# Kernel optimization log

Hardware: AMD Instinct MI355X
Metric: run time of the kernel (lower is better)

Reference implementation:

```python
"""Bidirectional hybrid encoder layer (Hymba-style parallel head groups).

Each layer: one RMSNorm feeds one combined input projection whose columns are
partitioned between two head groups: (A) differential attention with a shared
T5 relative-position bias, and (B) a bidirectional Griffin RG-LRU block (centred
width-4 depthwise conv, forward + backward RG-LRU scans with separate gate/decay
parameters, GeLU output gate). Group outputs are concatenated and passed through
one output projection and a residual add, followed by a pre-normed SwiGLU FFN
with its own residual add. A final RMSNorm closes the trunk.

Inputs:  x (BATCH, SEQ, D_MODEL) float32 plus parameters (see setup_inputs).
Output:  (BATCH, SEQ, D_MODEL).
"""
import math
import jax, jax.numpy as jnp
from jax import lax

D_MODEL = 1024
BATCH = 8
SEQ = 4096
DEPTH = 1

D_ATTN = D_MODEL // 2
D_LRU = D_MODEL - D_ATTN
DIFF_HEAD_DIM = 64
N_DIFF_HEADS = D_ATTN // (2 * DIFF_HEAD_DIM)
DIFF_V_DIM = 2 * DIFF_HEAD_DIM
Q_BLOCK = 128
NUM_BUCKETS = 32
MAX_DISTANCE = 128
LRU_BLOCKS = 8
LRU_BLOCK_DIM = D_LRU // LRU_BLOCKS
CONV_WIDTH = 4
LRU_C = 8.0
D_FF = int(math.ceil(D_MODEL * 8 / 3 / 256) * 256)
D_IN = 3 * D_ATTN + 2 * D_LRU
NORM_EPS = 1e-6


def rms_norm(x, g):
    xf = x.astype(jnp.float32)
    y = xf * lax.rsqrt(jnp.mean(xf * xf, axis=-1, keepdims=True) + NORM_EPS)
    return (y * g.astype(jnp.float32)).astype(x.dtype)


def t5_bucket(rel):
    """Bidirectional T5 bucket of relative distance rel = key_pos - query_pos."""
    half = NUM_BUCKETS // 2
    ret = jnp.where(rel > 0, half, 0)
    n = jnp.abs(rel)
    max_exact = half // 2
    nf = jnp.maximum(n, 1).astype(jnp.float32)
    large = max_exact + (jnp.log(nf / max_exact) / math.log(MAX_DISTANCE / max_exact)
                         * (half - max_exact)).astype(jnp.int32)
    large = jnp.minimum(large, half - 1)
    return ret + jnp.where(n < max_exact, n, large)


def diff_attention(q, k, v, lam, rel_bias, subln_g, lambda_init):
    """q,k: (B,S,D_ATTN) -> heads (H,2,d); v: (B,S,D_ATTN) -> (H,2d). Returns (B,S,D_ATTN)."""
    B, S, _ = q.shape
    H, Dh, Dv = N_DIFF_HEADS, DIFF_HEAD_DIM, DIFF_V_DIM
    nb = S // Q_BLOCK
    q = q.reshape(B, S, H, 2, Dh)
    k = k.reshape(B, S, H, 2, Dh)
    v = v.reshape(B, S, H, Dv).transpose(0, 2, 1, 3)
    k1 = k[:, :, :, 0].transpose(0, 2, 1, 3)
    k2 = k[:, :, :, 1].transpose(0, 2, 1, 3)
    q1b = q[:, :, :, 0].transpose(0, 2, 1, 3).reshape(B, H, nb, Q_BLOCK, Dh).transpose(2, 0, 1, 3, 4)
    q2b = q[:, :, :, 1].transpose(0, 2, 1, 3).reshape(B, H, nb, Q_BLOCK, Dh).transpose(2, 0, 1, 3, 4)
    starts = jnp.arange(nb, dtype=jnp.int32) * Q_BLOCK
    key_pos = jnp.arange(S, dtype=jnp.int32)
    scale = 1.0 / math.sqrt(Dh)
    table = rel_bias.astype(jnp.float32)

    def one_block(args):
        q1_blk, q2_blk, start = args
        q_pos = start + jnp.arange(Q_BLOCK, dtype=jnp.int32)
        bucket = t5_bucket(key_pos[None, :] - q_pos[:, None])
        bias = table[bucket].transpose(2, 0, 1)[None]
        s1 = jnp.einsum('bhqd,bhkd->bhqk', q1_blk, k1).astype(jnp.float32) * scale + bias
        s2 = jnp.einsum('bhqd,bhkd->bhqk', q2_blk, k2).astype(jnp.float32) * scale + bias
        attn = jax.nn.softmax(s1, axis=-1) - lam * jax.nn.softmax(s2, axis=-1)
        return jnp.einsum('bhqk,bhkd->bhqd', attn.astype(v.dtype), v)

    o = lax.map(one_block, (q1b, q2b, starts))
    o = o.transpose(1, 0, 3, 2, 4).reshape(B, S, H, Dv)
    o = rms_norm(o, subln_g) * (1.0 - lambda_init)
    return o.reshape(B, S, H * Dv)


def block_diag_linear(x, w, b):
    """x: (B,S,D_LRU); w: (LRU_BLOCKS, bd, bd); b: (D_LRU,)."""
    B, S, _ = x.shape
    xb = x.reshape(B, S, LRU_BLOCKS, LRU_BLOCK_DIM)
    return jnp.einsum('bsnd,nde->bsne', xb, w).reshape(B, S, D_LRU) + b


def centred_depthwise_conv(x, w, b):
    """Width-4 centred depthwise conv over positions (offsets -2..+1). w: (4, D_LRU)."""
    S = x.shape[1]
    xp = jnp.pad(x, ((0, 0), (CONV_WIDTH // 2, CONV_WIDTH - 1 - CONV_WIDTH // 2), (0, 0)))
    out = sum(xp[:, t:t + S] * w[t] for t in range(CONV_WIDTH))
    return out + b


def rglru_direction(xc, w_r, b_r, w_i, b_i, lam, reverse):
    """One RG-LRU scan over positions. xc: (B,S,D_LRU) float32."""
    r = jax.nn.sigmoid(block_diag_linear(xc, w_r, b_r))
    i = jax.nn.sigmoid(block_diag_linear(xc, w_i, b_i))
    log_a = -LRU_C * r * jax.nn.softplus(-lam)
    a = jnp.exp(log_a)
    u = jnp.sqrt(-jnp.expm1(2.0 * log_a)) * (i * xc)

    def combine(left, right):
        a1, b1 = left
        a2, b2 = right
        return a1 * a2, a2 * b1 + b2

    _, h = lax.associative_scan(combine, (a, u), reverse=reverse, axis=1)
    return h


def bidirectional_rglru_group(xr, gr, conv_w, conv_b, w_rg, b_rg, w_ig, b_ig, lru_lambda):
    xf = xr.astype(jnp.float32)
    xc = centred_depthwise_conv(xf, conv_w.astype(jnp.float32), conv_b.astype(jnp.float32))
    h_fwd = rglru_direction(xc, w_rg[0].astype(jnp.float32), b_rg[0].astype(jnp.float32),
                            w_ig[0].astype(jnp.float32), b_ig[0].astype(jnp.float32),
                            lru_lambda[0].astype(jnp.float32), reverse=False)
    h_bwd = rglru_direction(xc, w_rg[1].astype(jnp.float32), b_rg[1].astype(jnp.float32),
                            w_ig[1].astype(jnp.float32), b_ig[1].astype(jnp.float32),
                            lru_lambda[1].astype(jnp.float32), reverse=True)
    y = jax.nn.gelu(gr.astype(jnp.float32)) * (h_fwd + h_bwd)
    return y.astype(xr.dtype)


def setup_inputs(seed: int = 0) -> dict:
    key = jax.random.key(seed)
    ks = jax.random.split(key, 24)
    f32 = jnp.float32

    def nrm(k, shape, scale):
        return jax.random.normal(k, shape, f32) * scale

    def gain(k, shape):
        return 1.0 + 0.05 * jax.random.normal(k, shape, f32)

    u = jax.random.uniform(ks[13], (DEPTH, 2, D_LRU), f32, 0.9, 0.999)
    a0 = u ** (1.0 / LRU_C)
    lru_lambda = jnp.log(a0) - jnp.log1p(-a0)
    return {
        "x": jax.random.normal(ks[0], (BATCH, SEQ, D_MODEL), f32),
        "attn_norm_g": gain(ks[1], (DEPTH, D_MODEL)),
        "w_in": nrm(ks[2], (DEPTH, D_MODEL, D_IN), D_MODEL ** -0.5),
        "lambda_q1": nrm(ks[3], (DEPTH, DIFF_HEAD_DIM), 0.1),
        "lambda_k1": nrm(ks[4], (DEPTH, DIFF_HEAD_DIM), 0.1),
        "lambda_q2": nrm(ks[5], (DEPTH, DIFF_HEAD_DIM), 0.1),
        "lambda_k2": nrm(ks[6], (DEPTH, DIFF_HEAD_DIM), 0.1),
        "subln_g": gain(ks[7], (DEPTH, DIFF_V_DIM)),
        "rel_bias": nrm(ks[8], (NUM_BUCKETS, N_DIFF_HEADS), 0.5),
        "conv_w": nrm(ks[9], (DEPTH, CONV_WIDTH, D_LRU), CONV_WIDTH ** -0.5),
        "conv_b": nrm(ks[10], (DEPTH, D_LRU), 0.01),
        "w_rg": nrm(ks[11], (DEPTH, 2, LRU_BLOCKS, LRU_BLOCK_DIM, LRU_BLOCK_DIM), LRU_BLOCK_DIM ** -0.5),
        "b_rg": nrm(ks[12], (DEPTH, 2, D_LRU), 0.01),
        "w_ig": nrm(ks[14], (DEPTH, 2, LRU_BLOCKS, LRU_BLOCK_DIM, LRU_BLOCK_DIM), LRU_BLOCK_DIM ** -0.5),
        "b_ig": nrm(ks[15], (DEPTH, 2, D_LRU), 0.01),
        "lru_lambda": lru_lambda,
        "w_out": nrm(ks[16], (DEPTH, D_MODEL, D_MODEL), D_MODEL ** -0.5),
        "ffn_norm_g": gain(ks[17], (DEPTH, D_MODEL)),
        "w_gate": nrm(ks[18], (DEPTH, D_MODEL, D_FF), D_MODEL ** -0.5),
        "w_up": nrm(ks[19], (DEPTH, D_MODEL, D_FF), D_MODEL ** -0.5),
        "w_down": nrm(ks[20], (DEPTH, D_FF, D_MODEL), D_FF ** -0.5),
        "final_norm_g": gain(ks[21], (D_MODEL,)),
    }


def reference(x, attn_norm_g, w_in, lambda_q1, lambda_k1, lambda_q2, lambda_k2, subln_g,
              rel_bias, conv_w, conv_b, w_rg, b_rg, w_ig, b_ig, lru_lambda, w_out,
              ffn_norm_g, w_gate, w_up, w_down, final_norm_g):
    h = x
    for l in range(DEPTH):
        lambda_init = 0.8 - 0.6 * math.exp(-0.3 * l)
        n = rms_norm(h, attn_norm_g[l])
        proj = jnp.einsum('bsd,de->bse', n, w_in[l])
        q, k, v, xr, gr = jnp.split(
            proj, [D_ATTN, 2 * D_ATTN, 3 * D_ATTN, 3 * D_ATTN + D_LRU], axis=-1)
        lam = (jnp.exp(jnp.sum(lambda_q1[l].astype(jnp.float32) * lambda_k1[l].astype(jnp.float32)))
               - jnp.exp(jnp.sum(lambda_q2[l].astype(jnp.float32) * lambda_k2[l].astype(jnp.float32)))
               + lambda_init)
        y_attn = diff_attention(q, k, v, lam, rel_bias, subln_g[l], lambda_init)
        y_lru = bidirectional_rglru_group(xr, gr, conv_w[l], conv_b[l], w_rg[l], b_rg[l],
                                          w_ig[l], b_ig[l], lru_lambda[l])
        mixed = jnp.concatenate([y_attn, y_lru], axis=-1)
        h = h + jnp.einsum('bse,ed->bsd', mixed, w_out[l])
        n2 = rms_norm(h, ffn_norm_g[l])
        g = jnp.einsum('bsd,df->bsf', n2, w_gate[l])
        up = jnp.einsum('bsd,df->bsf', n2, w_up[l])
        h = h + jnp.einsum('bsf,fd->bsd', jax.nn.silu(g) * up, w_down[l])
    return rms_norm(h, final_norm_g)
```

## Files before the change

kernel.hip:

```cpp
#include <hip/hip_runtime.h>
#include <hip/hip_cooperative_groups.h>
#include <cstdio>
#include <cstdint>
#include <cmath>
#define STAGE 4
namespace pg8 {
#define PG8_LAS __attribute__((address_space(3)))
typedef unsigned short bf16_t;
typedef short bf16x8 __attribute__((ext_vector_type(8)));
typedef float f32x4 __attribute__((ext_vector_type(4)));
typedef unsigned u32x4 __attribute__((ext_vector_type(4)));
constexpr int BM = 256, BK = 64, HALF = 128, HTB = HALF * BK * 2  , STAGE_BYTES = 8 * HTB, NXCD = 8, WGM = 8;

__host__ __device__ __forceinline__ int lds_byte(int r, int c) { const int st = (r >> 4) * 2 + (c >> 5), rr = r & 15, cc = c & 31, ob = rr * 64 + cc * 2; return st * 1024 + (ob ^ (((ob >> 9) & 1) << 5)); }
__host__ __device__ __forceinline__ void stage_rc(int b, int& R, int& C) { const int st = b / 1024, sb = b % 1024, swz = sb ^ (((sb >> 9) & 1) << 5); R = (st >> 1) * 16 + swz / 64; C = (st & 1) * 32 + (swz % 64) / 2; }
__host__ __device__ __forceinline__ int perm32(int rho) { const int n = rho >> 4, i = rho & 15; return 8 * (i >> 2) + 4 * n + (i & 3); }

struct Unit { int pm, pn; };
struct Gemm { const bf16_t* A; const bf16_t* Bt; int M, N, K; };

struct StaticOrder {
    int nM, nN, nwg, G, c;
    __host__ __device__ void init(int M, int N, int G_, int c_) { nM = M / BM; nN = N / BM; nwg = nM * nN; G = G_; c = c_; }
    __host__ __device__ bool next(int i, Unit& u) const {
// ... 278 lines not shown
#define XB_TMO      128
#define XB_XCNT(j)  (256  + 64 * (j))
#define XB_XSUB(j)  (1280 + 64 * (j))
#define XB_XGEN(j)  (2304 + 64 * (j))
#define XB_TOP      3328
#define XB_TOPGEN   3392
#define XCD_BAR_WORDS 3456
#define XB_SPIN_CAP (1u << 18)

__device__ __forceinline__ unsigned xb_ld(unsigned* p)              { return __hip_atomic_load(p, __ATOMIC_RELAXED, __HIP_MEMORY_SCOPE_AGENT); }
__device__ __forceinline__ unsigned xb_add(unsigned* p, unsigned v) { return __hip_atomic_fetch_add(p, v, __ATOMIC_RELAXED, __HIP_MEMORY_SCOPE_AGENT); }
__device__ __forceinline__ unsigned xb_xcc_id() { return (unsigned)__builtin_amdgcn_s_getreg((3 << 11) | 20) & 0xFu; }
#define XB_SPIN(cond, bar) do { unsigned _sp = 0; while (cond) { __builtin_amdgcn_s_sleep(1); \
    if ((++_sp & 255u) == 0u) { if (xb_ld(&(bar)[XB_TMO])) break; if (_sp > XB_SPIN_CAP) { atomicAdd(&(bar)[XB_TMO], 1u); break; } } } } while (0)

struct XcdBarrier {
    unsigned* bar; unsigned x;
    volatile LAS unsigned* st;
};

__device__ __forceinline__ XcdBarrier xcd_barrier_post(unsigned* bar, volatile LAS unsigned* st) {
    XcdBarrier b; b.bar = bar; b.x = xb_xcc_id(); b.st = st;
    if (threadIdx.x == 0) st[2] = xb_add(&bar[XB_XCNT(b.x)], 1u);
    return b;
}
__device__ __forceinline__ void xcd_barrier_complete(unsigned* bar, unsigned x, unsigned& nloc, unsigned& nx) {
    const unsigned G = gridDim.x * gridDim.y * gridDim.z;
    unsigned sum, cnt, mine, sp = 0u;
    for (;;) {
        sum = 0u; cnt = 0u; mine = 0u;
#pragma unroll
        for (unsigned j = 0; j < 16; ++j) { const unsigned c = xb_ld(&bar[XB_XCNT(j)]); sum += c; cnt += (c > 0u) ? 1u : 0u; mine = (j == x) ? c : mine; }
        if (sum == G) break;
        __builtin_amdgcn_s_sleep(1);
        if ((++sp & 255u) == 0u) { if (xb_ld(&bar[XB_TMO])) break; if (sp > XB_SPIN_CAP) { atomicAdd(&bar[XB_TMO], 1u); break; } }
    }
    nloc = mine > 0u ? mine : 1u; nx = cnt > 0u ? cnt : 1u;
}

__device__ __forceinline__ void xcd_barrier(const XcdBarrier& b) {
    asm volatile("s_waitcnt vmcnt(0)" ::: "memory");
    __syncthreads();
    if (threadIdx.x == 0) {
        unsigned* bar = b.bar;
        __builtin_amdgcn_s_waitcnt(0);
        unsigned nloc = b.st[0], nx = b.st[1];
        if (nloc == 0u) { xcd_barrier_complete(bar, b.x, nloc, nx); b.st[0] = nloc; b.st[1] = nx; }
        const unsigned old = xb_add(&bar[XB_XSUB(b.x)], 1u);
        const unsigned gen = old / nloc;
        if (old + 1u == (gen + 1u) * nloc) {
            __builtin_amdgcn_fence(__ATOMIC_RELEASE, "agent");
            asm volatile("s_waitcnt vmcnt(0)" ::: "memory");
            const unsigned og = xb_add(&bar[XB_TOP], 1u);
            const unsigned tg = og / nx;
            if (og + 1u == (tg + 1u) * nx) xb_add(&bar[XB_TOPGEN], 1u);
            else XB_SPIN(xb_ld(&bar[XB_TOPGEN]) == tg, bar);
            __builtin_amdgcn_fence(__ATOMIC_ACQUIRE, "agent");
            xb_add(&bar[XB_XGEN(b.x)], 1u);
            asm volatile("s_waitcnt vmcnt(0)" ::: "memory");
        } else {
            XB_SPIN(xb_ld(&bar[XB_XGEN(b.x)]) == gen, bar);
            __builtin_amdgcn_fence(__ATOMIC_ACQUIRE, "agent");
            asm volatile("s_waitcnt vmcnt(0)" ::: "memory");
        }
    }
    __syncthreads();
}

}
namespace mk {
#define LAS __attribute__((address_space(3)))
typedef unsigned short bf16_t;
typedef short bf16x8 __attribute__((ext_vector_type(8)));
typedef short s16x4 __attribute__((ext_vector_type(4)));
typedef float f32x4 __attribute__((ext_vector_type(4)));
typedef float f32x16 __attribute__((ext_vector_type(16)));
typedef unsigned u32x4 __attribute__((ext_vector_type(4)));
typedef unsigned u32x2 __attribute__((ext_vector_type(2)));
constexpr int NB = 8, S = 4096, D = 1024, M = NB * S, NH = 4, DFF = 2816, DIN = 2560, NWAVES = 8;
constexpr float EPS = 1e-6f, LOG2E = 1.4426950408889634f;
constexpr float QSCALE = 0.125f * LOG2E;
constexpr size_t MiB = 1u << 20;
constexpr size_t WS_WIN = 1 * MiB, WS_WOUT = 6 * MiB, WS_WGU = 8 * MiB, WS_WDN = 19 * MiB, WS_RSS1 = 25 * MiB, WS_RSS2 = 27 * MiB;
constexpr size_t WS_XN = 32 * MiB, WS_Q = 96 * MiB, WS_KT = 128 * MiB, WS_VT = 160 * MiB, WS_XR = 192 * MiB, WS_GR = 224 * MiB, WS_HF = 256 * MiB, WS_MIXED = 320 * MiB, WS_ACT = 96 * MiB, WS_END = 384 * MiB;
static_assert(WS_ACT + (size_t)M * DFF * 2 <= WS_MIXED, "act overlays Q..HF only");
constexpr int RING_BYTES = 131072, LDS_MISC = 131072, LDS_BYTES = 147456;

__device__ __forceinline__ unsigned cvt_pk_bf16(float lo, float hi) { return pg8::cvt_pk_bf16(lo, hi); }
__device__ __forceinline__ float bf2f(unsigned short b) { return __uint_as_float(((unsigned)b) << 16); }
__device__ __forceinline__ float wave_sum(float v) {
#pragma unroll
    for (int o = 1; o < 64; o <<= 1) v += __shfl_xor(v, o);
    return v;
}
__device__ __forceinline__ float fast_sigmoid(float x) { return __builtin_amdgcn_rcpf(1.0f + __builtin_amdgcn_exp2f(-LOG2E * x)); }

template <int MAP  >
__device__ __forceinline__ void p0_transpose_item(const float* W, int K, int N, bf16_t* WT, const float* gk, LAS float* scr, int item, int lane) {
    const int nblk = N / 32, kb = item / nblk, nb = item % nblk, k0 = 64 * kb, n0 = 32 * nb;
#pragma unroll
    for (int i = 0; i < 32; ++i) { const int kk = 2 * i + (lane >> 5); float v = W[(size_t)(k0 + kk) * N + n0 + (lane & 31)]; if (gk) v *= gk[k0 + kk]; scr[kk * 33 + (lane & 31)] = v; }
    asm volatile("s_waitcnt lgkmcnt(0)" ::: "memory");
    const int c = lane & 7;
#pragma unroll
    for (int j = 0; j < 4; ++j) { const int n = (lane >> 3) + 8 * j; const LAS float* s = scr + (8 * c) * 33 + n;
        u32x4 o; o.x = cvt_pk_bf16(s[0 * 33], s[1 * 33]); o.y = cvt_pk_bf16(s[2 * 33], s[3 * 33]); o.z = cvt_pk_bf16(s[4 * 33], s[5 * 33]); o.w = cvt_pk_bf16(s[6 * 33], s[7 * 33]);
        const int f = n0 + n; const int drow = (MAP == 0) ? f : (256 * (f >> 7) + (f & 127) + (MAP == 2 ? 128 : 0));
        *(u32x4*)(WT + (size_t)drow * K + k0 + 8 * c) = o; }
    asm volatile("s_waitcnt lgkmcnt(0)" ::: "memory");
}
template <int NR>
__device__ __forceinline__ void rms_rows_to_bf16(const float* xrow, const float* g, bf16_t* orow, int lane) {
    const f32x4* gr = (const f32x4*)g + lane;
    f32x4 v[NR][4]; float s[NR];
#pragma unroll
    for (int q = 0; q < NR; ++q) { const f32x4* xr = (const f32x4*)(xrow + (size_t)q * D) + lane;
#pragma unroll
        for (int j = 0; j < 4; ++j) v[q][j] = __builtin_nontemporal_load(xr + 64 * j); }
#pragma unroll
    for (int q = 0; q < NR; ++q) { float a = 0.f;
#pragma unroll
        for (int j = 0; j < 4; ++j) a += (v[q][j][0] * v[q][j][0] + v[q][j][1] * v[q][j][1]) + (v[q][j][2] * v[q][j][2] + v[q][j][3] * v[q][j][3]);
        s[q] = a; }
#pragma unroll
    for (int o = 1; o < 64; o <<= 1)
#pragma unroll
        for (int q = 0; q < NR; ++q) s[q] += __shfl_xor(s[q], o);
    f32x4 gg[4];
#pragma unroll
    for (int j = 0; j < 4; ++j) gg[j] = gr[64 * j];
#pragma unroll
    for (int q = 0; q < NR; ++q) { const float rstd = 1.0f / sqrtf(s[q] * (1.f / D) + EPS); u32x2* o8 = (u32x2*)(orow + (size_t)q * D) + lane;
#pragma unroll
        for (int j = 0; j < 4; ++j) { u32x2 w; w.x = cvt_pk_bf16(v[q][j][0] * rstd * gg[j][0], v[q][j][1] * rstd * gg[j][1]); w.y = cvt_pk_bf16(v[q][j][2] * rstd * gg[j][2], v[q][j][3] * rstd * gg[j][3]); o8[64 * j] = w; } }
}

namespace att {
constexpr int NT = S / 64, SLOT = 16384, LDS_K = 0, LDS_V = 3 * SLOT, LDS_OST = 4 * SLOT, LDS_X = 0;
constexpr int LDS_WSF = LDS_MISC, LDS_BIAS = LDS_MISC + 2048, LDS_TOT = LDS_MISC + 3072, LDS_CW = LDS_MISC + 5120, LDS_BIAS2 = LDS_MISC + 8704;
constexpr int THR = 8;
typedef LAS const char* lds_cptr;
typedef short v4i16_t __attribute__((ext_vector_type(4)));
__device__ __forceinline__ int crow(int r, int hi) { return (r & 3) + 8 * (r >> 2) + 4 * hi; }
__device__ __forceinline__ void glds16(const void* gsrc, unsigned lds_dst) { unsigned keep;
    asm volatile("s_mov_b32 %0, m0\n\ts_mov_b32 m0, %2\n\ts_nop 0\n\tglobal_load_lds_dwordx4 %1, off\n\ts_mov_b32 m0, %0" : "=&s"(keep) : "v"(gsrc), "s"(lds_dst) : "memory"); }
__device__ __forceinline__ s16x4 vtr(lds_cptr p) { return __builtin_bit_cast(s16x4, __builtin_amdgcn_ds_read_tr16_b64_v4i16((LAS v4i16_t*)p)); }
#define ATT_MX3(a, b, c) __builtin_fmaxf(__builtin_fmaxf((a), (b)), (c))
__device__ __forceinline__ float rowmax(const f32x16& p0, const f32x16& p1) {
    float a = ATT_MX3(p0[0], p0[1], p1[0]), b = ATT_MX3(p0[2], p0[3], p1[1]); a = ATT_MX3(a, p1[2], p1[3]);
#pragma unroll
    for (int r = 4; r < 16; r += 4) { a = ATT_MX3(a, p0[r], p0[r + 1]); b = ATT_MX3(b, p0[r + 2], p0[r + 3]); a = ATT_MX3(a, p1[r], p1[r + 1]); b = ATT_MX3(b, p1[r + 2], p1[r + 3]); }
    float m = __builtin_fmaxf(a, b); auto rr = __builtin_amdgcn_permlane32_swap(__float_as_uint(m), __float_as_uint(m), false, false);
    return __builtin_fmaxf(__uint_as_float(rr[0]), __uint_as_float(rr[1]));
}
#define ATT_WAIT_BAR(N) asm volatile("s_waitcnt vmcnt(" #N ") lgkmcnt(0)\n\ts_barrier" ::: "memory")
#define ATT_MFMA(a, b, c) __builtin_amdgcn_mfma_f32_32x32x16_bf16(a, b, c, 0, 0, 0)

template <bool FIRST>
__device__ __forceinline__ void tile_h1(int t, lds_cptr kp, const bf16x8 (&qr)[4], f32x16 (&o)[4], u32x4 (&pw)[4], float& mhat, float& l_reg,
                                        LAS float* wsf, const LAS float* btab, int qrow, int qw0, float c_left, float c_right, int r32, int hi) {
    const int relmin = 64 * t - qw0 - 31, relmax = 64 * t + 63 - qw0;
    const bool band = !(relmax <= -91 || relmin >= 91);
    const float cb = band ? 0.f : (relmin >= 91 ? c_right : c_left);
    f32x16 p0, p1;
    const f32x16 z16 = (f32x16){0.f, 0.f, 0.f, 0.f, 0.f, 0.f, 0.f, 0.f, 0.f, 0.f, 0.f, 0.f, 0.f, 0.f, 0.f, 0.f};
#pragma unroll
    for (int d0 = 0; d0 < 4; ++d0) {
// ... 150 lines not shown
      l_reg += sacc;
#pragma unroll
      for (int g = 0; g < 16; ++g) pw[g >> 2][g & 3] = cvt_pk_bf16(ATT_F(sb0, sb1, 2 * g), ATT_F(sb0, sb1, 2 * g + 1));
      const lds_cptr vp_ = vp0 + vprev;
#pragma unroll
      for (int ks = 0; ks < 4; ++ks)
#pragma unroll
          for (int db = 0; db < 4; ++db) { const s16x4 lo = vtr(vp_ + db * 4096 + ks * 1024), h4 = vtr(vp_ + db * 4096 + ks * 1024 + 512);
              const bf16x8 vf = (bf16x8){lo[0], lo[1], lo[2], lo[3], h4[0], h4[1], h4[2], h4[3]}; o[db] = ATT_MFMA(__builtin_bit_cast(bf16x8, pw[ks]), vf, o[db]); } }
#undef ATT_STEP
#undef ATT_RESC
#undef ATT_DECIDE2
#undef ATT_MAXP
#undef ATT_BIAS
#undef ATT_EX2
#undef ATT_EX3
#undef ATT_EX
#undef ATT_GBF
#undef ATT_GA
#undef ATT_VRD
#undef ATT_KRD
#undef ATT_F
#undef ATT_PIN
#undef ATT_SB
    { auto rr = __builtin_amdgcn_permlane32_swap(__float_as_uint(l_reg), __float_as_uint(l_reg), false, false); l_reg = __uint_as_float(rr[0]) + __uint_as_float(rr[1]); }
    const float scale_q = (mp == 0 ? 1.0f : lam) * __builtin_amdgcn_rcpf(l_reg);
    if (hi == 0) wsf[r32] = scale_q;
    asm volatile("s_waitcnt lgkmcnt(0)" ::: "memory");
    float sc[16];
#pragma unroll
    for (int r = 0; r < 16; ++r) sc[r] = wsf[crow(r, hi)];
    asm volatile("s_waitcnt lgkmcnt(0)\n\ts_barrier" ::: "memory");
    LAS float* X = (LAS float*)(lds + LDS_X) + wq * 4096 + lane;
    if (mp == 1) {
#pragma unroll
        for (int db = 0; db < 4; ++db)
#pragma unroll
            for (int r = 0; r < 16; ++r) X[(db * 16 + r) * 64] = o[db][r] * sc[r];
    }
    asm volatile("s_waitcnt lgkmcnt(0)\n\ts_barrier" ::: "memory");
    if (mp == 0) {
        float ss[16];
#pragma unroll
        for (int r = 0; r < 16; ++r) ss[r] = 0.f;
#pragma unroll
        for (int db = 0; db < 4; ++db)
#pragma unroll
            for (int r = 0; r < 16; ++r) { const float d = o[db][r] * sc[r] - X[(db * 16 + r) * 64]; o[db][r] = d; ss[r] += d * d; }
#pragma unroll
        for (int r = 0; r < 16; ++r) {
#pragma unroll
            for (int x = 1; x < 32; x <<= 1) ss[r] += __shfl_xor(ss[r], x);
            ss[r] = __builtin_amdgcn_rsqf(ss[r] * (1.0f / 128.0f) + EPS) * 0.8f;
        }
        LAS bf16_t* stg = (LAS bf16_t*)(lds + LDS_OST) + wq * 4096;
#pragma unroll
        for (int db = 0; db < 4; ++db) { const float g = subln_g[db * 32 + r32];
#pragma unroll
            for (int r = 0; r < 16; ++r) { const unsigned w = cvt_pk_bf16(o[db][r] * ss[r] * g, 0.f); stg[crow(r, hi) * 128 + db * 32 + r32] = (bf16_t)(w & 0xffffu); } }
        asm volatile("s_waitcnt lgkmcnt(0)" ::: "memory");
        bf16_t* Ow = MIXED + (rowbase + qw0) * 1024 + h * 128;
#pragma unroll
        for (int i = 0; i < 8; ++i) { const int row = i * 4 + (lane >> 4), ch = lane & 15; const u32x4 v = *(const LAS u32x4*)(stg + row * 128 + ch * 8); *(u32x4*)(Ow + (size_t)row * 1024 + ch * 8) = v; }
    }
    asm volatile("s_waitcnt vmcnt(0) lgkmcnt(0)\n\ts_barrier" ::: "memory");
#undef ATT_DMA_TILE
#undef ATT_ROT
}
}

namespace lru {
template <int N> __device__ __forceinline__ float dpp_shr(float v, float ident) {
    return __int_as_float(__builtin_amdgcn_update_dpp(__float_as_int(ident), __float_as_int(v), 0x110 + N, 0xF, 0xF, false));
}
#define LRU_MFMA16(a, b, c) __builtin_amdgcn_mfma_f32_16x16x32_bf16(a, b, c, 0, 0, 0)
__device__ __forceinline__ void lru_rows(bf16x8 (&rowv)[2][7], __amdgpu_buffer_rsrc_t xsrd, int dir, int Pb, int ch0) {
#pragma unroll
    for (int k = 0; k < 7; ++k) {
        const int tt = dir ? (S - Pb - k) : (Pb - 2 + k);
#pragma unroll
        for (int ks = 0; ks < 2; ++ks) rowv[ks][k] = __builtin_bit_cast(bf16x8, __builtin_amdgcn_raw_buffer_load_b128(xsrd, (tt * 512 + ch0 + 32 * ks) * 2, 0, 0));
    }
}
__device__ __forceinline__ void lru_item(int b, int cg, const bf16_t* XR, const bf16_t* GR, float* HF, bf16_t* MIXED, LAS unsigned char* lds,
                                         const float* conv_w, const float* conv_b, const float* w_rg, const float* b_rg, const float* w_ig, const float* b_ig, const float* lru_lambda) {
    const int tid = threadIdx.x, lane = tid & 63, p = lane & 15, g = lane >> 4; const int wid = __builtin_amdgcn_readfirstlane(tid >> 6);
    const int n = cg >> 2, e16 = cg & 3, c0 = n * 64 + e16 * 16;
    const size_t rowbase = (size_t)b * S;
    const __amdgpu_buffer_rsrc_t XRb = __builtin_amdgcn_make_buffer_rsrc((void*)(XR + rowbase * 512), (short)0, S * 512 * 2, 0x00020000); const int ch0 = n * 64 + 8 * g;
    LAS float* tot = (LAS float*)(lds + att::LDS_TOT);
    bf16x8 idf;
#pragma unroll
    for (int j = 0; j < 8; ++j) idf[j] = ((8 * g + j) == (16 * (e16 & 1) + p)) ? (short)0x3f80 : (short)0;
    int par = 0;
    LAS float* cwl = (LAS float*)(lds + att::LDS_CW);
    if (tid < 320) { const int j = tid >> 6, c = tid & 63; cwl[tid] = (j < 4) ? conv_w[j * 512 + n * 64 + c] : conv_b[n * 64 + c]; }
    __syncthreads();
    for (int dir = 0; dir < 2; ++dir) {
        bf16x8 wrf[2], wif[2];
#pragma unroll
        for (int ks = 0; ks < 2; ++ks) {
            unsigned wr_[4], wi_[4];
#pragma unroll
            for (int j2 = 0; j2 < 4; ++j2) { const int d = 32 * ks + 8 * g + 2 * j2; const size_t i0 = ((size_t)((dir * 8 + n) * 64 + d)) * 64 + e16 * 16 + p;
                wr_[j2] = cvt_pk_bf16(w_rg[i0], w_rg[i0 + 64]); wi_[j2] = cvt_pk_bf16(w_ig[i0], w_ig[i0 + 64]); }
            wrf[ks] = __builtin_bit_cast(bf16x8, (u32x4){wr_[0], wr_[1], wr_[2], wr_[3]}); wif[ks] = __builtin_bit_cast(bf16x8, (u32x4){wi_[0], wi_[1], wi_[2], wi_[3]});
        }
        float br[4], bi[4], sp8[4], carry[4];
#pragma unroll
        for (int r = 0; r < 4; ++r) { const int c = dir * 512 + c0 + 4 * g + r; br[r] = b_rg[c] * -LOG2E; bi[r] = b_ig[c] * -LOG2E; const float lm = lru_lambda[c]; sp8[r] = 8.0f * LOG2E * ((-lm > 20.0f) ? -lm : log1pf(expf(-lm)));     carry[r] = 0.f; }
        LAS u32x4* lst = (LAS u32x4*)lds + tid;
        lst[0 * 512] = __builtin_bit_cast(u32x4, wrf[0]); lst[1 * 512] = __builtin_bit_cast(u32x4, wrf[1]); lst[2 * 512] = __builtin_bit_cast(u32x4, wif[0]); lst[3 * 512] = __builtin_bit_cast(u32x4, wif[1]);
        lst[4 * 512] = __builtin_bit_cast(u32x4, (f32x4){br[0], br[1], br[2], br[3]}); lst[5 * 512] = __builtin_bit_cast(u32x4, (f32x4){bi[0], bi[1], bi[2], bi[3]}); lst[6 * 512] = __builtin_bit_cast(u32x4, (f32x4){sp8[0], sp8[1], sp8[2], sp8[3]}); lst[7 * 512] = __builtin_bit_cast(u32x4, idf);
        for (int sc = 0; sc < 8; ++sc) {
            const int P0 = sc * 512 + wid * 64, Pb = P0 + 4 * p;
            f32x4 ar[4], ai[4], ax[4];
            {
                bf16x8 rowv[2][7];
                lru_rows(rowv, XRb, dir, Pb, ch0);
                int zoff = 0; asm volatile("" : "+v"(zoff));
                const LAS float* cwi = cwl + zoff;
                const LAS u32x4* lsi = (const LAS u32x4*)lds + tid + zoff;
                const bf16x8 wrf0 = __builtin_bit_cast(bf16x8, lsi[0 * 512]), wrf1 = __builtin_bit_cast(bf16x8, lsi[1 * 512]), wif0 = __builtin_bit_cast(bf16x8, lsi[2 * 512]), wif1 = __builtin_bit_cast(bf16x8, lsi[3 * 512]), idf_ = __builtin_bit_cast(bf16x8, lsi[7 * 512]);
                u32x4 xfu[4][2];
#pragma unroll
                for (int ks = 0; ks < 2; ++ks) {
#pragma unroll
                    for (int eh = 0; eh < 2; ++eh) {
                        const int cl4 = 32 * ks + 8 * g + 4 * eh;
                        f32x4 wj[4];
#pragma unroll
                        for (int j = 0; j < 4; ++j) wj[j] = *(const LAS f32x4*)(cwi + (dir ? 3 - j : j) * 64 + cl4);
                        const f32x4 bb = *(const LAS f32x4*)(cwi + 256 + cl4);
                        f32x4 xr[7];
#pragma unroll
                        for (int k = 0; k < 7; ++k) { const u32x4 rw = __builtin_bit_cast(u32x4, rowv[ks][k]); const unsigned d0 = rw[2 * eh], d1 = rw[2 * eh + 1];
                            xr[k] = (f32x4){__uint_as_float(d0 << 16), __uint_as_float(d0 & 0xffff0000u), __uint_as_float(d1 << 16), __uint_as_float(d1 & 0xffff0000u)}; }
#pragma unroll
                        for (int i = 0; i < 4; ++i) {
                            f32x4 a4 = bb;
#pragma unroll
                            for (int j = 0; j < 4; ++j) a4 += wj[j] * xr[i + j];
                            xfu[i][ks][2 * eh] = cvt_pk_bf16(a4[0], a4[1]); xfu[i][ks][2 * eh + 1] = cvt_pk_bf16(a4[2], a4[3]);
                        }
                        __builtin_amdgcn_sched_barrier(0);
                    }
                }
                bf16x8 xf[4][2];
#pragma unroll
                for (int i = 0; i < 4; ++i) { xf[i][0] = __builtin_bit_cast(bf16x8, xfu[i][0]); xf[i][1] = __builtin_bit_cast(bf16x8, xfu[i][1]); }
                const f32x4 z = (f32x4){0.f, 0.f, 0.f, 0.f};
#pragma unroll
                for (int i = 0; i < 4; ++i) {
                    ar[i] = LRU_MFMA16(wrf0, xf[i][0], z); ar[i] = LRU_MFMA16(wrf1, xf[i][1], ar[i]);
                    ai[i] = LRU_MFMA16(wif0, xf[i][0], z); ai[i] = LRU_MFMA16(wif1, xf[i][1], ai[i]);
                    ax[i] = LRU_MFMA16(idf_, (e16 & 2) ? xf[i][1] : xf[i][0], z);
                }
            }
            float hh[4][4], cpp[4][4], Al[4], Hl[4];
            int zoff2 = 0; asm volatile("" : "+v"(zoff2));
            const LAS f32x4* lsg = (const LAS f32x4*)lds + tid + zoff2;
            const f32x4 brv = lsg[4 * 512], biv = lsg[5 * 512], spv = lsg[6 * 512];
#pragma unroll
            for (int r = 0; r < 4; ++r) {
                float h = 0.f, cp = 1.f;
#pragma unroll
                for (int i = 0; i < 4; ++i) {
                    const float rg = __builtin_amdgcn_rcpf(1.0f + __builtin_amdgcn_exp2f(ar[i][r] * -LOG2E + brv[r])), ig = __builtin_amdgcn_rcpf(1.0f + __builtin_amdgcn_exp2f(ai[i][r] * -LOG2E + biv[r]));
                    const float a_ = __builtin_amdgcn_exp2f(-rg * spv[r]);
                    const float om = __builtin_fmaf(-a_, a_, 1.0f);
                    const float u_ = __builtin_amdgcn_sqrtf(om) * (ig * ax[i][r]);
                    h = a_ * h + u_; cp = a_ * cp; hh[i][r] = h; cpp[i][r] = cp;
                }
                Al[r] = cp; Hl[r] = h;
            }
#define LRU_KS(NN) do { _Pragma("unroll") for (int r = 0; r < 4; ++r) { const float Ap = dpp_shr<NN>(Al[r], 1.0f), Hp = dpp_shr<NN>(Hl[r], 0.0f); Hl[r] = Al[r] * Hp + Hl[r]; Al[r] = Al[r] * Ap; } } while (0)
            LRU_KS(1); LRU_KS(2); LRU_KS(4); LRU_KS(8);
#undef LRU_KS
            float Aex[4], Hex[4];
#pragma unroll
            for (int r = 0; r < 4; ++r) { Aex[r] = dpp_shr<1>(Al[r], 1.0f); Hex[r] = dpp_shr<1>(Hl[r], 0.0f); }
            if (p == 15) {
#pragma unroll
                for (int r = 0; r < 4; ++r) { tot[((par * 8 + wid) * 16 + 4 * g + r) * 2] = Al[r]; tot[((par * 8 + wid) * 16 + 4 * g + r) * 2 + 1] = Hl[r]; }
            }
            asm volatile("s_waitcnt lgkmcnt(0)\n\ts_barrier" ::: "memory");
            float cin[4];
#pragma unroll
            for (int r = 0; r < 4; ++r) cin[r] = 0.f;
#pragma unroll
            for (int w = 0; w < 8; ++w) {
                const f32x4 t0 = *(const LAS f32x4*)(tot + ((par * 8 + w) * 16 + 4 * g) * 2), t1 = *(const LAS f32x4*)(tot + ((par * 8 + w) * 16 + 4 * g) * 2 + 4);
                const float Aw[4] = {t0[0], t0[2], t1[0], t1[2]}, Hw[4] = {t0[1], t0[3], t1[1], t1[3]};
#pragma unroll
                for (int r = 0; r < 4; ++r) { if (w == wid) cin[r] = carry[r]; carry[r] = Aw[r] * carry[r] + Hw[r]; }
            }
            par ^= 1;
            f32x4 hfv[4]; u32x2 gv[4];
            if (dir) {
#pragma unroll
                for (int i = 0; i < 4; ++i) { const int tok = S - 1 - (Pb + i); hfv[i] = *(const f32x4*)(HF + (rowbase + tok) * 512 + c0 + 4 * g); gv[i] = *(const u32x2*)(GR + (rowbase + tok) * 512 + c0 + 4 * g); }
            }
            float cl[4];
#pragma unroll
            for (int r = 0; r < 4; ++r) cl[r] = Aex[r] * cin[r] + Hex[r];
#pragma unroll
            for (int i = 0; i < 4; ++i) {
                const int P = Pb + i; const int tok = dir ? (S - 1 - P) : P;
                f32x4 hv;
#pragma unroll
                for (int r = 0; r < 4; ++r) hv[r] = hh[i][r] + cpp[i][r] * cl[r];
                if (dir == 0) *(f32x4*)(HF + (rowbase + tok) * 512 + c0 + 4 * g) = hv;
                else {
                    const float gr4[4] = {__uint_as_float(gv[i].x << 16), __uint_as_float(gv[i].x & 0xffff0000u), __uint_as_float(gv[i].y << 16), __uint_as_float(gv[i].y & 0xffff0000u)};
                    float y[4];
#pragma unroll
                    for (int r = 0; r < 4; ++r) { const float x = gr4[r]; const float gl = x * fast_sigmoid(1.5957691216057308f * (x + 0.044715f * x * x * x)); y[r] = gl * (hv[r] + hfv[i][r]); }
                    u32x2 w; w.x = cvt_pk_bf16(y[0], y[1]); w.y = cvt_pk_bf16(y[2], y[3]);
                    *(u32x2*)(MIXED + (rowbase + tok) * 1024 + 512 + c0 + 4 * g) = w;
                }
            }
        }
        __syncthreads();
    }
}
}
struct Args { const float* in[22]; float* out; unsigned char* ws; int ph_lo, ph_hi; };
constexpr int N_PHASES = 6;

__global__ void __launch_bounds__(NWAVES * 64, 2) mk_fwd(Args args) {
    extern __shared__ __attribute__((aligned(16))) unsigned char lds_raw[];
    LAS unsigned char* lds = (LAS unsigned char*)lds_raw;
    const int tid = threadIdx.x, lane = tid & 63; const int wave = __builtin_amdgcn_readfirstlane(tid >> 6);
    const int G = gridDim.x, bx = blockIdx.x; const int vcu = (G % 8 == 0) ? (bx % 8) * (G / 8) + bx / 8 : bx;
    unsigned char* ws = args.ws;
    const float* x = args.in[0]; float* out = args.out;
    bf16_t* WIN = (bf16_t*)(ws + WS_WIN); bf16_t* WOUT = (bf16_t*)(ws + WS_WOUT); bf16_t* WGU = (bf16_t*)(ws + WS_WGU); bf16_t* WDN = (bf16_t*)(ws + WS_WDN);
    float* RSS1 = (float*)(ws + WS_RSS1); float* RSS2 = (float*)(ws + WS_RSS2);
    bf16_t* XN = (bf16_t*)(ws + WS_XN); bf16_t* HB = XN;
    bf16_t* Qb = (bf16_t*)(ws + WS_Q); bf16_t* KT = (bf16_t*)(ws + WS_KT); bf16_t* VT = (bf16_t*)(ws + WS_VT); bf16_t* XR = (bf16_t*)(ws + WS_XR); bf16_t* GR = (bf16_t*)(ws + WS_GR);
    float* HF = (float*)(ws + WS_HF); bf16_t* MIXED = (bf16_t*)(ws + WS_MIXED); bf16_t* ACT = (bf16_t*)(ws + WS_ACT);
    const int lo = args.ph_lo, hi = args.ph_hi;
    volatile LAS unsigned* bst = (volatile LAS unsigned*)(lds + LDS_MISC + 8192);
    if (tid == 0) { bst[0] = 0u; bst[1] = 0u; bst[2] = 0u; }
    __syncthreads();
    xb::XcdBarrier bar = xb::xcd_barrier_post((unsigned*)ws, bst);
    if (lo > 1000) cooperative_groups::this_grid().sync();
#define IN(k) (lo <= (k) && (k) < hi)
#ifndef REP_PHASE
#define REP_PHASE -1
#endif
#define REPS(k) ((REP_PHASE == (k)) ? 2 : 1)
#define REPSYNC(k, rep) do { if ((rep) + 1 < REPS(k)) xb::xcd_barrier(bar); } while (0)
#define SEAM(k) do { if (IN(k) && IN((k) + 1)) { xb::xcd_barrier(bar); } } while (0)

    if (IN(0)) for (int rep = 0; rep < REPS(0); ++rep) {
        LAS float* scr = (LAS float*)(lds + wave * 16384);
        const int gw = vcu * NWAVES + wave, NGW = G * NWAVES;
        constexpr int I_IN = (D / 64) * (DIN / 32), I_OUT = (D / 64) * (D / 32), I_G = (D / 64) * (DFF / 32), I_DN = (DFF / 64) * (D / 32);
        constexpr int NITEMS = I_IN + I_OUT + 2 * I_G + I_DN;
        for (int it = gw; it < NITEMS; it += NGW) {
            int r = it;
            if (r < I_IN) { p0_transpose_item<0>(args.in[2], D, DIN, WIN, nullptr, scr, r, lane); continue; } r -= I_IN;
            if (r < I_OUT) { p0_transpose_item<0>(args.in[16], D, D, WOUT, nullptr, scr, r, lane); continue; } r -= I_OUT;
            if (r < I_G) { p0_transpose_item<1>(args.in[18], D, DFF, WGU, args.in[17], scr, r, lane); continue; } r -= I_G;
            if (r < I_G) { p0_transpose_item<2>(args.in[19], D, DFF, WGU, args.in[17], scr, r, lane); continue; } r -= I_G;
            p0_transpose_item<0>(args.in[20], DFF, D, WDN, nullptr, scr, r, lane);
        }
        for (int m = gw * 4; m < M; m += NGW * 4) rms_rows_to_bf16<4>(x + (size_t)m * D, args.in[1], XN + (size_t)m * D, lane);
        REPSYNC(0, rep);
    }
    SEAM(0);
    if (IN(1)) for (int rep = 0; rep < REPS(1); ++rep) {
        pg8::Gemm g{XN, WIN, M, DIN, D}; pg8::StaticOrder So; So.init(M, DIN, G, bx);
        pg8::EpiInProj E{Qb, KT, VT, XR, GR, QSCALE};
        pg8::gemm_phase<pg8::EpiInProj, pg8::StaticOrder, true, true>(lds, g, So, E);
        REPSYNC(1, rep);
    }
    SEAM(1);
    if (IN(2)) {
        float lam;
        { float s1 = 0.f, s2 = 0.f; for (int i = 0; i < 64; ++i) { s1 += args.in[3][i] * args.in[4][i]; s2 += args.in[5][i] * args.in[6][i]; } lam = expf(s1) - expf(s2) + 0.2f; }
        for (int rep = 0; rep < REPS(20); ++rep)
        for (int rnd = 0; rnd * G + vcu < NB * NH * 32; ++rnd) {
            const int u = rnd * G + vcu; int b_, h_, qb_;
            if (G == 256) { b_ = vcu >> 5; h_ = rnd; qb_ = vcu & 31; } else { qb_ = u & 31; h_ = (u >> 5) & 3; b_ = u >> 7; }
            att::attn_unit(b_, h_, qb_, Qb, KT, VT, MIXED, lds, lam, args.in[7], args.in[8]);
        }
        for (int rep = 0; rep < REPS(21); ++rep)
        for (int it = vcu; it < NB * 32; it += G) {
            const int b_ = it >> 5, cg = it & 31;
            lru::lru_item(b_, cg, XR, GR, HF, MIXED, lds, args.in[9], args.in[10], args.in[11], args.in[12], args.in[13], args.in[14], args.in[15]);
        }
    }
    SEAM(2);
    if (IN(3)) for (int rep = 0; rep < REPS(3); ++rep) {
        pg8::Gemm g{MIXED, WOUT, M, D, D}; pg8::StaticOrder So; So.init(M, D, G, bx);
        pg8::EpiResid<true, false> E{x, out, HB, RSS1, D};
        pg8::gemm_phase<pg8::EpiResid<true, false>, pg8::StaticOrder, true, true>(lds, g, So, E);
        REPSYNC(3, rep);
    }
    SEAM(3);
    if (IN(4)) for (int rep = 0; rep < REPS(4); ++rep) {
        pg8::Gemm g{HB, WGU, M, 2 * DFF, D}; pg8::StaticOrder So; So.init(M, 2 * DFF, G, bx);
        pg8::EpiGateUp E{ACT, RSS1, DFF, EPS};
        pg8::gemm_phase<pg8::EpiGateUp, pg8::StaticOrder, true, true>(lds, g, So, E);
        REPSYNC(4, rep);
    }
    SEAM(4);
    if (IN(5)) for (int rep = 0; rep < REPS(5); ++rep) {
        if (G == 256) {
#pragma unroll 1
            for (int half = 0; half < 2; ++half) {
                const size_t r0 = (size_t)half * (M / 2);
                pg8::Gemm g{ACT + r0 * DFF, WDN, M / 2, D, DFF}; pg8::StaticOrder So; So.init(M / 2, D, G, bx);
                pg8::EpiDownNorm E{HB + r0 * D, out + r0 * D, args.in[21], RSS2 + r0 * 4, (unsigned*)ws + 4096 + 64 * 64 * half, D, EPS};
                pg8::gemm_phase<pg8::EpiDownNorm, pg8::StaticOrder, false, true>(lds, g, So, E);
                __syncthreads();
            }
        }
        REPSYNC(5, rep);
    }
#if REP_PHASE == 99
    for (int i = 0; i < 20; ++i) xb::xcd_barrier(bar);
#endif
#undef IN
#undef SEAM
}
}
namespace dbg {
using namespace mk;
__global__ void __launch_bounds__(256) k_unpack_proj(const bf16_t* Qb, const bf16_t* KT, const bf16_t* VT, const bf16_t* XR, const bf16_t* GR, float* q, float* k, float* v, float* xr, float* gr) {
    const size_t idx = (size_t)blockIdx.x * 256 + threadIdx.x;
    const int c = (int)(idx & 511); const int row = (int)(idx >> 9); const int b = row >> 12, tok = row & 4095, t = tok >> 6, rr = tok & 63;
    q[idx] = bf2f(Qb[idx]) * (1.0f / QSCALE);
    { const int h = c >> 7, w = c & 127, s = w >> 6, d = w & 63, chunk = d >> 3, j = d & 7;
      k[idx] = bf2f(KT[((((size_t)(b * 4 + h) * 2 + s) * 64 + t) * 8 + chunk) * 512 + rr * 8 + j]); }
    { const int h = c >> 7, dv = c & 127, db = dv >> 5, cc = dv & 31;
      v[idx] = bf2f(VT[(((size_t)(b * 4 + h) * 64 + t) * 4 + db) * 2048 + rr * 32 + cc]); }
    xr[idx] = bf2f(XR[idx]); gr[idx] = bf2f(GR[idx]);
}
__global__ void __launch_bounds__(256) k_unpack_bf16(const bf16_t* src, float* dst) { const size_t idx = (size_t)blockIdx.x * 256 + threadIdx.x; dst[idx] = bf2f(src[idx]); }
}

#ifndef STAGE
#define STAGE 4
#endif
static void mk_launch_phases(const mk::Args& a0, int lo, int hi, int grid, hipStream_t stream, bool coop) {
    mk::Args a = a0; a.ph_lo = lo; a.ph_hi = hi;
    if (coop) { void* args[] = {&a}; hipError_t e = hipLaunchCooperativeKernel((const void*)mk::mk_fwd, dim3(grid), dim3(mk::NWAVES * 64), args, mk::LDS_BYTES, stream);
        if (e != hipSuccess) fprintf(stderr, "cooperative launch failed: %s (grid %d)\n", hipGetErrorString(e), grid); }
    else { hipLaunchKernelGGL(mk::mk_fwd, dim3(grid), dim3(mk::NWAVES * 64), mk::LDS_BYTES, stream, a); }
}

extern "C" void kernel_launch(void* const* d_in, const int* in_sizes, int n_in, void* d_out, int out_size, void* d_ws, size_t ws_size, hipStream_t stream) {
    static int grid = 0;
    if (grid == 0) {
        int dev = 0, cus = 0, per_cu = 0;
        hipGetDevice(&dev); hipDeviceGetAttribute(&cus, hipDeviceAttributeMultiprocessorCount, dev);
        if (hipFuncSetAttribute((const void*)mk::mk_fwd, hipFuncAttributeMaxDynamicSharedMemorySize, mk::LDS_BYTES) != hipSuccess) { fprintf(stderr, "hipFuncSetAttribute failed\n"); grid = -1; return; }
        if (hipOccupancyMaxActiveBlocksPerMultiprocessor(&per_cu, (const void*)mk::mk_fwd, mk::NWAVES * 64, mk::LDS_BYTES) != hipSuccess || per_cu < 1) { fprintf(stderr, "occupancy query: %d\n", per_cu); per_cu = 1; }
        (void)hipGetLastError();
        grid = cus * 1;
        if (n_in != 22 || ws_size < 512u * mk::MiB) fprintf(stderr, "kernel_launch: unexpected n_in %d / ws_size %zu\n", n_in, ws_size);
    }
    if (grid < 0) return;
    if (hipMemsetAsync(d_ws, 0, 65536, stream) != hipSuccess) { fprintf(stderr, "memset failed\n"); return; }
    mk::Args a{};
    for (int i = 0; i < 22; ++i) a.in[i] = (const float*)d_in[i];
    a.out = (float*)d_out; a.ws = (unsigned char*)d_ws;
    char* ws = (char*)d_ws; const size_t MiB = 1u << 20;
#if STAGE == 4
    mk_launch_phases(a, 0, mk::N_PHASES, grid, stream, true);
#elif STAGE == 3
    for (int p = 0; p < mk::N_PHASES; ++p) mk_launch_phases(a, p, p + 1, grid, stream, false);
#elif STAGE == 1
    for (int p = 0; p < 2; ++p) mk_launch_phases(a, p, p + 1, grid, stream, false);
    float* q = (float*)(ws + 32 * MiB), *k = (float*)(ws + 256 * MiB), *v = (float*)(ws + 320 * MiB), *xr = (float*)(ws + 384 * MiB), *gr = (float*)(ws + 448 * MiB);
    dbg::k_unpack_proj<<<mk::M * 512 / 256, 256, 0, stream>>>((const mk::bf16_t*)(ws + mk::WS_Q), (const mk::bf16_t*)(ws + mk::WS_KT), (const mk::bf16_t*)(ws + mk::WS_VT), (const mk::bf16_t*)(ws + mk::WS_XR), (const mk::bf16_t*)(ws + mk::WS_GR), q, k, v, xr, gr);
    float* mixed = (float*)(ws + 96 * MiB);
    nv::naive_mid(d_in, q, k, v, xr, gr, mixed, stream);
    nv::naive_tail(d_in, mixed, (float*)d_out, (float*)(ws + 0), (float*)(ws + 128 * MiB), stream);
#elif STAGE == 2
    for (int p = 0; p < 3; ++p) mk_launch_phases(a, p, p + 1, grid, stream, false);
    float* mixed = (float*)(ws + 0);
    dbg::k_unpack_bf16<<<mk::M * 1024 / 256, 256, 0, stream>>>((const mk::bf16_t*)(ws + mk::WS_MIXED), mixed);
    nv::naive_tail(d_in, mixed, (float*)d_out, (float*)(ws + 0), (float*)(ws + 128 * MiB), stream);
#endif
}
```

Before: 1.368 ms.

## Precompute LRU depthwise conv once into workspace shared by both scan directions

Each LRU work item now computes the centred width-4 depthwise conv for its quarter of the sequence and stores it as bf16 in a new workspace buffer. The four sibling items that share a batch and channel block then synchronise through a global atomic counter before the scans start. Both the forward and backward scans read the precomputed conv output, prefetching the next chunk after the MFMAs, so the conv is no longer recomputed inside each scan direction. The cost is extra global writes and reads, plus a spin barrier between items that deadlocks (until its iteration cap) if the siblings are not co-resident. The spin uses a bounded timeout and relies on a larger memset to zero the counters.

```diff
diff --git a/kernel.hip b/kernel.hip
--- a/kernel.hip
+++ b/kernel.hip
@@ -384,7 +384,7 @@
 constexpr float QSCALE = 0.125f * LOG2E;
 constexpr size_t MiB = 1u << 20;
 constexpr size_t WS_WIN = 1 * MiB, WS_WOUT = 6 * MiB, WS_WGU = 8 * MiB, WS_WDN = 19 * MiB, WS_RSS1 = 25 * MiB, WS_RSS2 = 27 * MiB;
-constexpr size_t WS_XN = 32 * MiB, WS_Q = 96 * MiB, WS_KT = 128 * MiB, WS_VT = 160 * MiB, WS_XR = 192 * MiB, WS_GR = 224 * MiB, WS_HF = 256 * MiB, WS_MIXED = 320 * MiB, WS_ACT = 96 * MiB, WS_END = 384 * MiB;
+constexpr size_t WS_XN = 32 * MiB, WS_Q = 96 * MiB, WS_KT = 128 * MiB, WS_VT = 160 * MiB, WS_XR = 192 * MiB, WS_GR = 224 * MiB, WS_HF = 256 * MiB, WS_MIXED = 320 * MiB, WS_ACT = 96 * MiB, WS_XC = 384 * MiB, WS_END = 416 * MiB;
 static_assert(WS_ACT + (size_t)M * DFF * 2 <= WS_MIXED, "act overlays Q..HF only");
 constexpr int RING_BYTES = 131072, LDS_MISC = 131072, LDS_BYTES = 147456;
 
@@ -701,7 +701,7 @@
         for (int ks = 0; ks < 2; ++ks) rowv[ks][k] = __builtin_bit_cast(bf16x8, __builtin_amdgcn_raw_buffer_load_b128(xsrd, (tt * 512 + ch0 + 32 * ks) * 2, 0, 0));
     }
 }
-__device__ __forceinline__ void lru_item(int b, int cg, const bf16_t* XR, const bf16_t* GR, float* HF, bf16_t* MIXED, LAS unsigned char* lds,
+__device__ __forceinline__ void lru_item(int b, int cg, const bf16_t* XR, const bf16_t* GR, float* HF, bf16_t* MIXED, bf16_t* XC, unsigned* sib_cnt, LAS unsigned char* lds,
                                          const float* conv_w, const float* conv_b, const float* w_rg, const float* b_rg, const float* w_ig, const float* b_ig, const float* lru_lambda) {
     const int tid = threadIdx.x, lane = tid & 63, p = lane & 15, g = lane >> 4; const int wid = __builtin_amdgcn_readfirstlane(tid >> 6);
     const int n = cg >> 2, e16 = cg & 3, c0 = n * 64 + e16 * 16;
@@ -715,6 +715,37 @@
     LAS float* cwl = (LAS float*)(lds + att::LDS_CW);
     if (tid < 320) { const int j = tid >> 6, c = tid & 63; cwl[tid] = (j < 4) ? conv_w[j * 512 + n * 64 + c] : conv_b[n * 64 + c]; }
     __syncthreads();
+    {
+        const int g8 = tid & 7, trow = tid >> 3;
+        const int c8 = n * 64 + 8 * g8;
+        f32x4 w0[4], w1[4];
+#pragma unroll
+        for (int j = 0; j < 4; ++j) { w0[j] = *(const LAS f32x4*)(cwl + j * 64 + 8 * g8); w1[j] = *(const LAS f32x4*)(cwl + j * 64 + 8 * g8 + 4); }
+        const f32x4 bb0 = *(const LAS f32x4*)(cwl + 256 + 8 * g8), bb1 = *(const LAS f32x4*)(cwl + 256 + 8 * g8 + 4);
+        for (int st = 0; st < 16; ++st) {
+            const int tok = e16 * 1024 + st * 64 + trow;
+            f32x4 a0 = bb0, a1 = bb1;
+#pragma unroll
+            for (int j = 0; j < 4; ++j) {
+                const u32x4 rw = __builtin_amdgcn_raw_buffer_load_b128(XRb, ((tok + j - 2) * 512 + c8) * 2, 0, 0);
+                a0 += w0[j] * (f32x4){__uint_as_float(rw[0] << 16), __uint_as_float(rw[0] & 0xffff0000u), __uint_as_float(rw[1] << 16), __uint_as_float(rw[1] & 0xffff0000u)};
+                a1 += w1[j] * (f32x4){__uint_as_float(rw[2] << 16), __uint_as_float(rw[2] & 0xffff0000u), __uint_as_float(rw[3] << 16), __uint_as_float(rw[3] & 0xffff0000u)};
+            }
+            *(u32x4*)(XC + (rowbase + tok) * 512 + c8) = (u32x4){cvt_pk_bf16(a0[0], a0[1]), cvt_pk_bf16(a0[2], a0[3]), cvt_pk_bf16(a1[0], a1[1]), cvt_pk_bf16(a1[2], a1[3])};
+        }
+        asm volatile("s_waitcnt vmcnt(0)" ::: "memory");
+        __syncthreads();
+        if (tid == 0) {
+            __builtin_amdgcn_fence(__ATOMIC_RELEASE, "agent");
+            asm volatile("s_waitcnt vmcnt(0)" ::: "memory");
+            __hip_atomic_fetch_add(sib_cnt, 1u, __ATOMIC_RELAXED, __HIP_MEMORY_SCOPE_AGENT);
+            unsigned sp = 0;
+            while (__hip_atomic_load(sib_cnt, __ATOMIC_RELAXED, __HIP_MEMORY_SCOPE_AGENT) < 4u) { __builtin_amdgcn_s_sleep(2); if (++sp > (1u << 22)) break; }
+            __builtin_amdgcn_fence(__ATOMIC_ACQUIRE, "agent");
+            asm volatile("s_waitcnt vmcnt(0)" ::: "memory");
+        }
+        __syncthreads();
+    }
     for (int dir = 0; dir < 2; ++dir) {
         bf16x8 wrf[2], wif[2];
 #pragma unroll
@@ -731,43 +762,17 @@
         LAS u32x4* lst = (LAS u32x4*)lds + tid;
         lst[0 * 512] = __builtin_bit_cast(u32x4, wrf[0]); lst[1 * 512] = __builtin_bit_cast(u32x4, wrf[1]); lst[2 * 512] = __builtin_bit_cast(u32x4, wif[0]); lst[3 * 512] = __builtin_bit_cast(u32x4, wif[1]);
         lst[4 * 512] = __builtin_bit_cast(u32x4, (f32x4){br[0], br[1], br[2], br[3]}); lst[5 * 512] = __builtin_bit_cast(u32x4, (f32x4){bi[0], bi[1], bi[2], bi[3]}); lst[6 * 512] = __builtin_bit_cast(u32x4, (f32x4){sp8[0], sp8[1], sp8[2], sp8[3]}); lst[7 * 512] = __builtin_bit_cast(u32x4, idf);
+        bf16x8 xf[4][2];
+#define LRU_XLOAD(PB_) do { _Pragma("unroll") for (int i = 0; i < 4; ++i) { const int tok_ = dir ? (S - 1 - ((PB_) + i)) : ((PB_) + i); \
+            _Pragma("unroll") for (int ks = 0; ks < 2; ++ks) xf[i][ks] = *(const bf16x8*)(XC + (rowbase + tok_) * 512 + ch0 + 32 * ks); } } while (0)
+        LRU_XLOAD(wid * 64 + 4 * p);
         for (int sc = 0; sc < 8; ++sc) {
             const int P0 = sc * 512 + wid * 64, Pb = P0 + 4 * p;
             f32x4 ar[4], ai[4], ax[4];
             {
-                bf16x8 rowv[2][7];
-                lru_rows(rowv, XRb, dir, Pb, ch0);
                 int zoff = 0; asm volatile("" : "+v"(zoff));
-                const LAS float* cwi = cwl + zoff;
                 const LAS u32x4* lsi = (const LAS u32x4*)lds + tid + zoff;
                 const bf16x8 wrf0 = __builtin_bit_cast(bf16x8, lsi[0 * 512]), wrf1 = __builtin_bit_cast(bf16x8, lsi[1 * 512]), wif0 = __builtin_bit_cast(bf16x8, lsi[2 * 512]), wif1 = __builtin_bit_cast(bf16x8, lsi[3 * 512]), idf_ = __builtin_bit_cast(bf16x8, lsi[7 * 512]);
-                u32x4 xfu[4][2];
-#pragma unroll
-                for (int ks = 0; ks < 2; ++ks) {
-#pragma unroll
-                    for (int eh = 0; eh < 2; ++eh) {
-                        const int cl4 = 32 * ks + 8 * g + 4 * eh;
-                        f32x4 wj[4];
-#pragma unroll
-                        for (int j = 0; j < 4; ++j) wj[j] = *(const LAS f32x4*)(cwi + (dir ? 3 - j : j) * 64 + cl4);
-                        const f32x4 bb = *(const LAS f32x4*)(cwi + 256 + cl4);
-                        f32x4 xr[7];
-#pragma unroll
-                        for (int k = 0; k < 7; ++k) { const u32x4 rw = __builtin_bit_cast(u32x4, rowv[ks][k]); const unsigned d0 = rw[2 * eh], d1 = rw[2 * eh + 1];
-                            xr[k] = (f32x4){__uint_as_float(d0 << 16), __uint_as_float(d0 & 0xffff0000u), __uint_as_float(d1 << 16), __uint_as_float(d1 & 0xffff0000u)}; }
-#pragma unroll
-                        for (int i = 0; i < 4; ++i) {
-                            f32x4 a4 = bb;
-#pragma unroll
-                            for (int j = 0; j < 4; ++j) a4 += wj[j] * xr[i + j];
-                            xfu[i][ks][2 * eh] = cvt_pk_bf16(a4[0], a4[1]); xfu[i][ks][2 * eh + 1] = cvt_pk_bf16(a4[2], a4[3]);
-                        }
-                        __builtin_amdgcn_sched_barrier(0);
-                    }
-                }
-                bf16x8 xf[4][2];
-#pragma unroll
-                for (int i = 0; i < 4; ++i) { xf[i][0] = __builtin_bit_cast(bf16x8, xfu[i][0]); xf[i][1] = __builtin_bit_cast(bf16x8, xfu[i][1]); }
                 const f32x4 z = (f32x4){0.f, 0.f, 0.f, 0.f};
 #pragma unroll
                 for (int i = 0; i < 4; ++i) {
@@ -775,6 +780,8 @@
                     ai[i] = LRU_MFMA16(wif0, xf[i][0], z); ai[i] = LRU_MFMA16(wif1, xf[i][1], ai[i]);
                     ax[i] = LRU_MFMA16(idf_, (e16 & 2) ? xf[i][1] : xf[i][0], z);
                 }
+                __builtin_amdgcn_sched_barrier(0);
+                if (sc < 7) LRU_XLOAD(Pb + 512);
             }
             float hh[4][4], cpp[4][4], Al[4], Hl[4];
             int zoff2 = 0; asm volatile("" : "+v"(zoff2));
@@ -909,7 +916,7 @@
         for (int rep = 0; rep < REPS(21); ++rep)
         for (int it = vcu; it < NB * 32; it += G) {
             const int b_ = it >> 5, cg = it & 31;
-            lru::lru_item(b_, cg, XR, GR, HF, MIXED, lds, args.in[9], args.in[10], args.in[11], args.in[12], args.in[13], args.in[14], args.in[15]);
+            lru::lru_item(b_, cg, XR, GR, HF, MIXED, (bf16_t*)(ws + WS_XC), (unsigned*)ws + 16384 + 64 * (it >> 2), lds, args.in[9], args.in[10], args.in[11], args.in[12], args.in[13], args.in[14], args.in[15]);
         }
     }
     SEAM(2);
@@ -984,7 +991,7 @@
         if (n_in != 22 || ws_size < 512u * mk::MiB) fprintf(stderr, "kernel_launch: unexpected n_in %d / ws_size %zu\n", n_in, ws_size);
     }
     if (grid < 0) return;
-    if (hipMemsetAsync(d_ws, 0, 65536, stream) != hipSuccess) { fprintf(stderr, "memset failed\n"); return; }
+    if (hipMemsetAsync(d_ws, 0, 131072, stream) != hipSuccess) { fprintf(stderr, "memset failed\n"); return; }
     mk::Args a{};
     for (int i = 0; i < 22; ++i) a.in[i] = (const float*)d_in[i];
     a.out = (float*)d_out; a.ws = (unsigned char*)d_ws;
```

Result: no change. 1.364 ms (-0.3%).
